# Kernel tuning notes

Hardware: AMD Instinct MI355X
Metric: run time of the kernel (lower is better)

## Reference

```python
"""Hybrid streaming-encoder residual block (DEPTH layers), chunk-causal.

Per layer (macaron layout, pre-RMSNorm, plain residual adds):
  h = h + 0.5 * SwiGLU_1(RMSNorm(h))
  h = h + W_out [ ChunkRelAttn(group A) || MultiScalePool(group B) ]   (parallel head groups,
        both fed by ONE combined input projection of RMSNorm(h))
  h = h + CrossAttn(RMSNorm(h), RMSNorm(mem))                          (4 heads, 256 memory tokens)
  h = h + 0.5 * SwiGLU_2(RMSNorm(h))
final RMSNorm.

Inputs:  x (BATCH, SEQ, D_MODEL) float32, mem (BATCH, 256, D_MODEL) float32, plus weights.
Output:  (BATCH, SEQ, D_MODEL).
"""
import jax, jax.numpy as jnp
from jax import lax

D_MODEL = 2048
BATCH = 16
SEQ = 2048
DEPTH = 1

CHUNK = 64
LEFT_CHUNKS = 8
BAND = (LEFT_CHUNKS + 1) * CHUNK

D_MIX = D_MODEL
D_ATTN = D_MIX // 2
ATTN_HEADS = 16
ATTN_HEAD_DIM = D_ATTN // ATTN_HEADS
REL_CLIP = 128
D_POOL = D_MIX - D_ATTN
POOL_WINDOWS = (2, 4, 8, 16)
N_POOL_GROUPS = len(POOL_WINDOWS)
POOL_GROUP_DIM = D_POOL // N_POOL_GROUPS
D_IN = 3 * D_ATTN + D_POOL

N_MEM = 256
CROSS_HEADS = 4
CROSS_HEAD_DIM = 128
D_CROSS = CROSS_HEADS * CROSS_HEAD_DIM

D_FF = ((8 * D_MODEL // 3) + 255) // 256 * 256
FFN_RES_WEIGHT = 0.5
EPS = 1e-6
NEG_INF = -1e30


def rmsnorm(x, g):
    xf = x.astype(jnp.float32)
    y = xf * lax.rsqrt(jnp.mean(xf * xf, axis=-1, keepdims=True) + EPS)
    return (y * g.astype(jnp.float32)).astype(x.dtype)


def swiglu(x, w_gate, w_up, w_down):
    return (jax.nn.silu(x @ w_gate) * (x @ w_up)) @ w_down


def chunk_rel_attention(q, k, v, rel_table):
    """q,k,v: (B, S, H, Dh). Each chunk of CHUNK queries attends to its own chunk and
    the LEFT_CHUNKS previous chunks (a BAND-long key band), plus a per-head learned bias
    indexed by the clipped relative distance (query pos - key pos)."""
    B, S, H, Dh = q.shape
    nc = S // CHUNK
    pad = LEFT_CHUNKS * CHUNK
    kp = jnp.pad(k, ((0, 0), (pad, 0), (0, 0), (0, 0)))
    vp = jnp.pad(v, ((0, 0), (pad, 0), (0, 0), (0, 0)))
    q_band = pad + jnp.arange(CHUNK)
    rel = q_band[:, None] - jnp.arange(BAND)[None, :]
    rel_idx = jnp.clip(rel, -REL_CLIP, REL_CLIP) + REL_CLIP
    bias = rel_table[:, rel_idx].astype(jnp.float32)
    scale = Dh ** -0.5
    qc = q.reshape(B, nc, CHUNK, H, Dh).transpose(1, 0, 2, 3, 4)

    def one_chunk(args):
        c, qb = args
        start = c * CHUNK
        kb = lax.dynamic_slice_in_dim(kp, start, BAND, axis=1)
        vb = lax.dynamic_slice_in_dim(vp, start, BAND, axis=1)
        s = jnp.einsum('bqhd,bkhd->bhqk', qb, kb).astype(jnp.float32) * scale + bias[None]
        valid = (start + jnp.arange(BAND)) >= pad
        s = jnp.where(valid[None, None, None, :], s, NEG_INF)
        p = jax.nn.softmax(s, axis=-1).astype(vb.dtype)
        return jnp.einsum('bhqk,bkhd->bqhd', p, vb)

    out = lax.map(one_chunk, (jnp.arange(nc), qc))
    return out.transpose(1, 0, 2, 3, 4).reshape(B, S, H * Dh)


def multiscale_pool(u, w_pool, pool_scale):
    """u: (B, S, D_POOL) split into N_POOL_GROUPS channel groups; group g takes the
    trailing mean over POOL_WINDOWS[g] frames (cumulative-sum form, fewer frames at the
    start) minus the frame itself, then a per-group linear map and per-channel scale."""
    B, S, _ = u.shape
    uf = u.astype(jnp.float32)
    cs = jnp.concatenate([jnp.zeros((B, 1, D_POOL), jnp.float32), jnp.cumsum(uf, axis=1)], axis=1)
    t = jnp.arange(S)
    diffs = []
    for g, w in enumerate(POOL_WINDOWS):
        lo = jnp.maximum(t + 1 - w, 0)
        count = (t + 1 - lo).astype(jnp.float32)
        csg = cs[..., g * POOL_GROUP_DIM:(g + 1) * POOL_GROUP_DIM]
        mean = (csg[:, 1:] - csg[:, lo]) / count[None, :, None]
        diffs.append(mean - uf[..., g * POOL_GROUP_DIM:(g + 1) * POOL_GROUP_DIM])
    d = jnp.stack(diffs, axis=2).astype(u.dtype)
    y = jnp.einsum('bsgc,gcd->bsgd', d, w_pool).reshape(B, S, D_POOL)
    return y * pool_scale


def memory_cross_attention(h, mem, w_cq, w_ckv, w_co):
    B, S, _ = h.shape
    q = (h @ w_cq).reshape(B, S, CROSS_HEADS, CROSS_HEAD_DIM)
    kv = mem @ w_ckv
    k = kv[..., :D_CROSS].reshape(B, N_MEM, CROSS_HEADS, CROSS_HEAD_DIM)
    v = kv[..., D_CROSS:].reshape(B, N_MEM, CROSS_HEADS, CROSS_HEAD_DIM)
    s = jnp.einsum('bshd,bmhd->bhsm', q, k).astype(jnp.float32) * (CROSS_HEAD_DIM ** -0.5)
    p = jax.nn.softmax(s, axis=-1).astype(v.dtype)
    o = jnp.einsum('bhsm,bmhd->bshd', p, v).reshape(B, S, D_CROSS)
    return o @ w_co


def setup_inputs(seed: int = 0) -> dict:
    key = jax.random.key(seed)
    ks = jax.random.split(key, 24)
    f32 = jnp.float32

    def w(k, shape, fan_in):
        return jax.random.normal(k, shape, f32) * (fan_in ** -0.5)

    def gain(k, shape):
        return 1.0 + 0.05 * jax.random.normal(k, shape, f32)

    L = DEPTH
    return {
        "x": jax.random.normal(ks[0], (BATCH, SEQ, D_MODEL), f32),
        "mem": jax.random.normal(ks[1], (BATCH, N_MEM, D_MODEL), f32),
        "ffn1_norm": gain(ks[2], (L, D_MODEL)),
        "ffn1_w_gate": w(ks[3], (L, D_MODEL, D_FF), D_MODEL),
        "ffn1_w_up": w(ks[4], (L, D_MODEL, D_FF), D_MODEL),
        "ffn1_w_down": w(ks[5], (L, D_FF, D_MODEL), D_FF),
        "mix_norm": gain(ks[6], (L, D_MODEL)),
        "w_in": w(ks[7], (L, D_MODEL, D_IN), D_MODEL),
        "rel_bias": 0.5 * jax.random.normal(ks[8], (L, ATTN_HEADS, 2 * REL_CLIP + 1), f32),
        "w_pool": w(ks[9], (L, N_POOL_GROUPS, POOL_GROUP_DIM, POOL_GROUP_DIM), POOL_GROUP_DIM),
        "pool_scale": gain(ks[10], (L, D_POOL)),
        "w_out": w(ks[11], (L, D_MIX, D_MODEL), D_MIX),
        "cross_norm": gain(ks[12], (L, D_MODEL)),
        "mem_norm": gain(ks[13], (L, D_MODEL)),
        "w_cq": w(ks[14], (L, D_MODEL, D_CROSS), D_MODEL),
        "w_ckv": w(ks[15], (L, D_MODEL, 2 * D_CROSS), D_MODEL),
        "w_co": w(ks[16], (L, D_CROSS, D_MODEL), D_CROSS),
        "ffn2_norm": gain(ks[17], (L, D_MODEL)),
        "ffn2_w_gate": w(ks[18], (L, D_MODEL, D_FF), D_MODEL),
        "ffn2_w_up": w(ks[19], (L, D_MODEL, D_FF), D_MODEL),
        "ffn2_w_down": w(ks[20], (L, D_FF, D_MODEL), D_FF),
        "final_norm": gain(ks[21], (D_MODEL,)),
    }


def reference(x, mem, ffn1_norm, ffn1_w_gate, ffn1_w_up, ffn1_w_down, mix_norm, w_in,
              rel_bias, w_pool, pool_scale, w_out, cross_norm, mem_norm, w_cq, w_ckv, w_co,
              ffn2_norm, ffn2_w_gate, ffn2_w_up, ffn2_w_down, final_norm):
    B, S, _ = x.shape
    h = x
    for l in range(DEPTH):
        h = h + FFN_RES_WEIGHT * swiglu(rmsnorm(h, ffn1_norm[l]), ffn1_w_gate[l], ffn1_w_up[l], ffn1_w_down[l])
        z = rmsnorm(h, mix_norm[l]) @ w_in[l]
        q = z[..., 0 * D_ATTN:1 * D_ATTN].reshape(B, S, ATTN_HEADS, ATTN_HEAD_DIM)
        k = z[..., 1 * D_ATTN:2 * D_ATTN].reshape(B, S, ATTN_HEADS, ATTN_HEAD_DIM)
        v = z[..., 2 * D_ATTN:3 * D_ATTN].reshape(B, S, ATTN_HEADS, ATTN_HEAD_DIM)
        u = z[..., 3 * D_ATTN:]
        y_attn = chunk_rel_attention(q, k, v, rel_bias[l])
        y_pool = multiscale_pool(u, w_pool[l], pool_scale[l])
        h = h + jnp.concatenate([y_attn, y_pool], axis=-1) @ w_out[l]
        h = h + memory_cross_attention(rmsnorm(h, cross_norm[l]), rmsnorm(mem, mem_norm[l]),
                                       w_cq[l], w_ckv[l], w_co[l])
        h = h + FFN_RES_WEIGHT * swiglu(rmsnorm(h, ffn2_norm[l]), ffn2_w_gate[l], ffn2_w_up[l], ffn2_w_down[l])
    return rmsnorm(h, final_norm)
```

## Files before the change

### kernel.hip

```cpp
#include <hip/hip_runtime.h>
#include <hip/hip_cooperative_groups.h>
#include <cstdio>
#include <cstdint>
namespace cg = cooperative_groups;

#define LAS __attribute__((address_space(3)))
typedef unsigned short bf16_t;
typedef short bf16x8 __attribute__((ext_vector_type(8)));
typedef float f32x4 __attribute__((ext_vector_type(4)));
typedef float f32x2 __attribute__((ext_vector_type(2)));
typedef unsigned u32x4 __attribute__((ext_vector_type(4)));
typedef unsigned u32x2 __attribute__((ext_vector_type(2)));

constexpr int BATCH = 16, SEQ = 2048, DM = 2048, MTOK = BATCH * SEQ;
constexpr int DFF = 5632, DIN = 4096, DATT = 1024, DPOOL = 1024, NMEM = 256, DCROSS = 512;
constexpr int NREL = 257;
constexpr float EPS = 1e-6f;
constexpr float LOG2E = 1.4426950408889634f;

constexpr size_t MiB = 1u << 20;
constexpr size_t WS_ROWSS = 0;
constexpr size_t WS_WGU1 = 1 * MiB, WS_WD1 = 45 * MiB, WS_WIN = 67 * MiB, WS_WP = 83 * MiB, WS_WOUT = 84 * MiB, WS_WCQ = 92 * MiB,
                 WS_WCKV = 94 * MiB, WS_WCO = 98 * MiB, WS_WGU2 = 100 * MiB, WS_WD2 = 144 * MiB;
constexpr size_t WS_HB = 166 * MiB;
constexpr size_t WS_ACT = 294 * MiB;
constexpr size_t WS_Z = 294 * MiB;
constexpr size_t WS_VT = 550 * MiB;
constexpr size_t WS_Y = 646 * MiB;
constexpr size_t WS_CQ = 646 * MiB, WS_CO = 678 * MiB;
constexpr size_t WS_DP = 774 * MiB;
constexpr size_t WS_MEMN = 838 * MiB;
constexpr size_t WS_KC = 854 * MiB;
constexpr size_t WS_VCT = 858 * MiB;
constexpr size_t WS_END = 862 * MiB;

#ifndef REP_G1NULL
#define REP_G1NULL 0
#endif
#ifndef REP_SYNC
#define REP_SYNC 0
#endif
#ifndef REP_G2
#define REP_G2 0
#endif
#ifndef REP_P0
#define REP_P0 1
#endif
#ifndef REP_G1
#define REP_G1 1
#endif
#ifndef REP_ATT
#define REP_ATT 1
#endif
#ifndef REP_G3
#define REP_G3 1
#endif
constexpr int LDS_BYTES = 147456;

__device__ __forceinline__ unsigned cvt_pk_bf16(float lo, float hi) { unsigned r; asm volatile("v_cvt_pk_bf16_f32 %0, %1, %2" : "=v"(r) : "v"(lo), "v"(hi)); return r; }
__device__ __forceinline__ float bf_lo(unsigned w) { return __uint_as_float(w << 16); }
__device__ __forceinline__ float bf_hi(unsigned w) { return __uint_as_float(w & 0xffff0000u); }
__device__ __forceinline__ float wave_sum(float v) {
#pragma unroll
    for (int o = 1; o < 64; o <<= 1) v += __shfl_xor(v, o);
    return v;
}

namespace pg8 {
constexpr int BM = 256, BK = 64, HALF = 128, HTB = HALF * BK * 2, STAGE_BYTES = 8 * HTB, NXCD = 8, WGM = 8;
__host__ __device__ __forceinline__ int lds_byte(int r, int c) { const int st = (r >> 4) * 2 + (c >> 5), rr = r & 15, cc = c & 31, ob = rr * 64 + cc * 2; return st * 1024 + (ob ^ (((ob >> 9) & 1) << 5)); }
__host__ __device__ __forceinline__ void stage_rc(int b, int& R, int& C) { const int st = b / 1024, sb = b % 1024, swz = sb ^ (((sb >> 9) & 1) << 5); R = (st >> 1) * 16 + swz / 64; C = (st & 1) * 32 + (swz % 64) / 2; }
__host__ __device__ __forceinline__ int perm32(int rho) { const int n = rho >> 4, i = rho & 15; return 8 * (i >> 2) + 4 * n + (i & 3); }

struct Unit { int pm, pn; };
struct Gemm { const bf16_t* A; const bf16_t* Bt; int lda, ldb, K, a_pn_step; };

struct StaticOrder {
    int nM, nN, nwg, G, c;
    __device__ void init(int M, int N, int G_, int c_) { nM = M / BM; nN = N / BM; nwg = nM * nN; G = G_; c = c_; }
    __device__ bool next(int i, Unit& u) const {
        const long L = (long)i * G + c; if (L >= nwg) return false;
        int wgid = (int)L; { const int q = nwg / NXCD, r = nwg % NXCD, xcd = wgid % NXCD, off = wgid / NXCD; wgid = (xcd < r ? xcd * (q + 1) : r * (q + 1) + (xcd - r) * q) + off; }
        const int nig = WGM * nN, gid = wgid / nig, fm = gid * WGM, gsz = (nM - fm) < WGM ? (nM - fm) : WGM;
        u.pm = fm + ((wgid % nig) % gsz); u.pn = (wgid % nig) / gsz; return true;
    }
};

struct EpiBf {
    bf16_t* O; int ldc; int col_off; const float* rowss; const float* colscale; int t_lo, t_hi, t_rows, t_cols; bf16_t* VT;
    __device__ __forceinline__ void operator()(const f32x4 (&acc)[2][2][4][2], const Unit& u, int wr, int wc, int fr, int fq) const {
        const int row0 = u.pm * BM + wr * 64 + fr, cl = wc * 32 + 8 * fq;
        const bool tr = (u.pn >= t_lo) && (u.pn < t_hi);
        f32x4 cs[2][2]; float rsv[8];
#pragma unroll
        for (int bj = 0; bj < 2; ++bj)
#pragma unroll
            for (int n = 0; n < 2; ++n) cs[bj][n] = colscale ? *(const f32x4*)(colscale + u.pn * BM + bj * HALF + cl + 4 * n) : (f32x4){1.f, 1.f, 1.f, 1.f};
#pragma unroll
        for (int i = 0; i < 8; ++i) rsv[i] = rowss ? rowss[row0 + (i >> 2) * HALF + (i & 3) * 16] : 0.f;
        asm volatile("" ::: "memory");
#pragma unroll
        for (int ai = 0; ai < 2; ++ai)
#pragma unroll
            for (int m = 0; m < 4; ++m) {
                const int row = row0 + ai * HALF + m * 16;
                const float rsc = rowss ? __builtin_amdgcn_rsqf(rsv[ai * 4 + m] * (1.0f / DM) + EPS) : 1.0f;
#pragma unroll
                for (int bj = 0; bj < 2; ++bj) {
                    const f32x4 v0 = acc[ai][bj][m][0] * rsc * cs[bj][0], v1 = acc[ai][bj][m][1] * rsc * cs[bj][1];
                    u32x4 w; w.x = cvt_pk_bf16(v0[0], v0[1]); w.y = cvt_pk_bf16(v0[2], v0[3]); w.z = cvt_pk_bf16(v1[0], v1[1]); w.w = cvt_pk_bf16(v1[2], v1[3]);
                    if (!tr) { *(u32x4*)(O + (size_t)row * ldc + col_off + u.pn * BM + bj * HALF + cl) = w; }
                    else {
                        const int cv = (u.pn - t_lo) * BM + bj * HALF + cl, b = row / t_rows, s = row - b * t_rows;
                        bf16_t* p = VT + ((size_t)b * t_cols + cv) * t_rows + s;
                        p[0] = (bf16_t)(w.x & 0xffffu); p[(size_t)t_rows] = (bf16_t)(w.x >> 16); p[(size_t)2 * t_rows] = (bf16_t)(w.y & 0xffffu); p[(size_t)3 * t_rows] = (bf16_t)(w.y >> 16);
                        p[(size_t)4 * t_rows] = (bf16_t)(w.z & 0xffffu); p[(size_t)5 * t_rows] = (bf16_t)(w.z >> 16); p[(size_t)6 * t_rows] = (bf16_t)(w.w & 0xffffu); p[(size_t)7 * t_rows] = (bf16_t)(w.w >> 16);
                    }
                }
            }
    }
};
__device__ __forceinline__ float silu_mul(float g, float u) { return g * __builtin_amdgcn_rcpf(1.0f + __expf(-g)) * u; }
struct EpiSwiglu {
    bf16_t* O; int ldc; const float* rowss;
    __device__ __forceinline__ void operator()(const f32x4 (&acc)[2][2][4][2], const Unit& u, int wr, int wc, int fr, int fq) const {
        const int row0 = u.pm * BM + wr * 64 + fr, cl = wc * 32 + 8 * fq;
        float rsv[8];
#pragma unroll
        for (int i = 0; i < 8; ++i) rsv[i] = rowss[row0 + (i >> 2) * HALF + (i & 3) * 16];
        asm volatile("" ::: "memory");
#pragma unroll
        for (int ai = 0; ai < 2; ++ai)
#pragma unroll
            for (int m = 0; m < 4; ++m) {
                const int row = row0 + ai * HALF + m * 16;
                const float rsc = __builtin_amdgcn_rsqf(rsv[ai * 4 + m] * (1.0f / DM) + EPS);
                const f32x4 g0 = acc[ai][0][m][0] * rsc, g1 = acc[ai][0][m][1] * rsc, u0 = acc[ai][1][m][0] * rsc, u1 = acc[ai][1][m][1] * rsc;
                u32x4 w;
                w.x = cvt_pk_bf16(silu_mul(g0[0], u0[0]), silu_mul(g0[1], u0[1])); w.y = cvt_pk_bf16(silu_mul(g0[2], u0[2]), silu_mul(g0[3], u0[3]));
                w.z = cvt_pk_bf16(silu_mul(g1[0], u1[0]), silu_mul(g1[1], u1[1])); w.w = cvt_pk_bf16(silu_mul(g1[2], u1[2]), silu_mul(g1[3], u1[3]));
                *(u32x4*)(O + (size_t)row * ldc + u.pn * HALF + cl) = w;
            }
    }
};
template <bool F32IN> struct EpiRes {
    const float* hin_f; bf16_t* hb; float* rowss_out; float alpha;
    static constexpr int DEPTH = F32IN ? 2 : 4, NV = F32IN ? 4 : 2;
    __device__ __forceinline__ void ld(f32x4 (&hv)[4], size_t off) const {
        if (F32IN) { hv[0] = *(const f32x4*)(hin_f + off); hv[1] = *(const f32x4*)(hin_f + off + 4); hv[2] = *(const f32x4*)(hin_f + off + HALF); hv[3] = *(const f32x4*)(hin_f + off + HALF + 4); }
        else { hv[0] = __builtin_bit_cast(f32x4, *(const u32x4*)(hb + off)); hv[1] = __builtin_bit_cast(f32x4, *(const u32x4*)(hb + off + HALF)); }
    }
    __device__ __forceinline__ void operator()(const f32x4 (&acc)[2][2][4][2], const Unit& u, int wr, int wc, int fr, int fq) const {
        const int row0 = u.pm * BM + wr * 64 + fr, cl = u.pn * BM + wc * 32 + 8 * fq;
        f32x4 hv[DEPTH][4];
#pragma unroll
        for (int gi = 0; gi < DEPTH; ++gi) ld(hv[gi], (size_t)(row0 + (gi >> 2) * HALF + (gi & 3) * 16) * DM + cl);
#pragma unroll
        for (int gi = 0; gi < 8; ++gi) {
            const int ai = gi >> 2, m = gi & 3, cb = gi % DEPTH;
            asm volatile("" ::: "memory");
            const int row = row0 + ai * HALF + m * 16; const size_t off = (size_t)row * DM + cl;
            float ss = 0.f;
            u32x4 wv[2];
#pragma unroll
            for (int bj = 0; bj < 2; ++bj) {
                f32x4 o0, o1;
                if (F32IN) { o0 = hv[cb][2 * bj]; o1 = hv[cb][2 * bj + 1]; }
                else { const u32x4 q = __builtin_bit_cast(u32x4, hv[cb][bj]); o0 = (f32x4){bf_lo(q.x), bf_hi(q.x), bf_lo(q.y), bf_hi(q.y)}; o1 = (f32x4){bf_lo(q.z), bf_hi(q.z), bf_lo(q.w), bf_hi(q.w)}; }
                const f32x4 h0 = o0 + acc[ai][bj][m][0] * alpha, h1 = o1 + acc[ai][bj][m][1] * alpha;
                ss += (h0[0] * h0[0] + h0[1] * h0[1]) + (h0[2] * h0[2] + h0[3] * h0[3]) + (h1[0] * h1[0] + h1[1] * h1[1]) + (h1[2] * h1[2] + h1[3] * h1[3]);
                wv[bj].x = cvt_pk_bf16(h0[0], h0[1]); wv[bj].y = cvt_pk_bf16(h0[2], h0[3]); wv[bj].z = cvt_pk_bf16(h1[0], h1[1]); wv[bj].w = cvt_pk_bf16(h1[2], h1[3]);
            }
            if (gi + DEPTH < 8) ld(hv[cb], (size_t)(row0 + ((gi + DEPTH) >> 2) * HALF + ((gi + DEPTH) & 3) * 16) * DM + cl);
            *(u32x4*)(hb + off) = wv[0]; *(u32x4*)(hb + off + HALF) = wv[1];
            ss += __shfl_xor(ss, 16); ss += __shfl_xor(ss, 32);
            if (rowss_out && fq == 0) unsafeAtomicAdd(rowss_out + row, ss);
        }
    }
};

struct EpiNull {
    __device__ __forceinline__ void operator()(const f32x4 (&acc)[2][2][4][2], const Unit& u, int wr, int wc, int fr, int fq) const {
#pragma unroll
        for (int ai = 0; ai < 2; ++ai)
#pragma unroll
            for (int bj = 0; bj < 2; ++bj)
#pragma unroll
                for (int m = 0; m < 4; ++m) asm volatile("" :: "v"(acc[ai][bj][m][0]), "v"(acc[ai][bj][m][1]));
    }
};

template <class Epi, bool ALIGN_EPI = true>
__device__ __forceinline__ void gemm_phase(LAS unsigned char* lds, const Gemm g, const StaticOrder& S, const Epi& E) {
    int tid_l = threadIdx.x; asm volatile("" : "+v"(tid_l));
    const int tid = tid_l, wid = __builtin_amdgcn_readfirstlane(tid >> 6), lane = tid & 63, wr = wid >> 2, wc = wid & 3, fr = lane & 15, fq = lane >> 4;
    const int K = g.K, nt = K / BK;
    unsigned voffA[2], voffB[2];
#pragma unroll
    for (int i = 0; i < 2; ++i) { int R, C; stage_rc(tid * 16 + i * 8192, R, C); const int Rb = (R & ~31) + perm32(R & 31);
        voffA[i] = (unsigned)(R * g.lda + C) * 2u; voffB[i] = (unsigned)(Rb * g.ldb + C) * 2u; }
    const size_t kstep = (size_t)(BK * 2);
    const size_t hstepA = (size_t)HALF * g.lda * 2, hstepB = (size_t)HALF * g.ldb * 2;
    const size_t tstepA = 2 * hstepA, tstepB = 2 * hstepB;
    const unsigned ldsw = (unsigned)wid * 1024u;
    const int aoff = lds_byte(wr * 64 + fr, fq * 8), boff = lds_byte(wc * 32 + fr, fq * 8);
#define PG8_SA(b, h) (((b) * 2 + (h)) * HTB)
#define PG8_SB(b, h) ((4 + (b) * 2 + (h)) * HTB)
#define PG8_STAGE(bufoff, gbase, voff) do { _Pragma("unroll") for (int _i = 0; _i < 2; ++_i) \
        __builtin_amdgcn_global_load_lds((const unsigned*)((const char*)(gbase) + (voff)[_i]), (LAS unsigned*)(lds + (bufoff) + ldsw + _i * 8192), 16, 0, 0); } while (0)
#define PG8_LDA(dst, b, h) do { _Pragma("unroll") for (int m = 0; m < 4; ++m) _Pragma("unroll") for (int k = 0; k < 2; ++k) dst[m][k] = *(const LAS bf16x8*)(lds + PG8_SA(b, h) + aoff + m * 2048 + k * 1024); } while (0)
#define PG8_LDB(dst, b, h) do { _Pragma("unroll") for (int n = 0; n < 2; ++n) _Pragma("unroll") for (int k = 0; k < 2; ++k) dst[n][k] = *(const LAS bf16x8*)(lds + PG8_SB(b, h) + boff + n * 2048 + k * 1024); } while (0)
#define PG8_MMA(ai, bj, At, Bt) do { __builtin_amdgcn_s_setprio(1); _Pragma("unroll") for (int m = 0; m < 4; ++m) _Pragma("unroll") for (int n = 0; n < 2; ++n) _Pragma("unroll") for (int k = 0; k < 2; ++k) \
        acc[ai][bj][m][n] = __builtin_amdgcn_mfma_f32_16x16x32_bf16(Bt[n][k], At[m][k], acc[ai][bj][m][n], 0, 0, 0); __builtin_amdgcn_s_setprio(0); } while (0)
#define PG8_WAIT_V(n) asm volatile("s_waitcnt vmcnt(" #n ")" ::: "memory")
#define PG8_WAIT_L(n) asm volatile("s_waitcnt lgkmcnt(" #n ")" ::: "memory")
#define PG8_BAR __builtin_amdgcn_s_barrier()
#define PG8_SCHED __builtin_amdgcn_sched_barrier(0)
    Unit cur, nxt; int ui = 0;
    if (!S.next(0, cur)) return;
    f32x4 acc[2][2][4][2];
#pragma unroll
    for (int a = 0; a < 2; ++a)
#pragma unroll
        for (int b = 0; b < 2; ++b)
#pragma unroll
            for (int m = 0; m < 4; ++m)
#pragma unroll
                for (int n = 0; n < 2; ++n) acc[a][b][m][n] = (f32x4){0.f, 0.f, 0.f, 0.f};
    bf16x8 At[4][2], B0[2][2], B1[2][2];
    const char* cA = (const char*)g.A + (size_t)cur.pm * tstepA + (size_t)cur.pn * g.a_pn_step; const char* cB = (const char*)g.Bt + (size_t)cur.pn * tstepB;
    PG8_STAGE(PG8_SB(0, 0), cB, voffB); PG8_STAGE(PG8_SB(0, 1), cB + hstepB, voffB); PG8_STAGE(PG8_SA(0, 0), cA, voffA); PG8_STAGE(PG8_SA(0, 1), cA + hstepA, voffA);
    if (wr == 1) PG8_BAR;
    PG8_WAIT_V(2); PG8_BAR;
    PG8_STAGE(PG8_SB(1, 0), cB + kstep, voffB); PG8_STAGE(PG8_SA(1, 0), cA + kstep, voffA); PG8_STAGE(PG8_SB(1, 1), cB + hstepB + kstep, voffB);
    PG8_WAIT_V(6); PG8_BAR;
    for (;;) {
        const bool has_next = S.next(ui + 1, nxt);
        const char* nA = has_next ? (const char*)g.A + (size_t)nxt.pm * tstepA + (size_t)nxt.pn * g.a_pn_step : cA; const char* nB = has_next ? (const char*)g.Bt + (size_t)nxt.pn * tstepB : cB;
        for (int t = 0; t < nt; t += 2) {
            const bool last = (t == nt - 2);
            const char* a1 = cA + (size_t)(t + 1) * kstep;
            const char* a2 = last ? nA : cA + (size_t)(t + 2) * kstep; const char* b2 = last ? nB : cB + (size_t)(t + 2) * kstep;
            const char* a3 = a2 + kstep; const char* b3 = b2 + kstep;
            PG8_LDB(B0, 0, 0); PG8_LDB(B1, 0, 1); PG8_SCHED; PG8_LDA(At, 0, 0); PG8_STAGE(PG8_SA(1, 1), a1 + hstepA, voffA);
            PG8_WAIT_V(8); PG8_WAIT_L(0); PG8_BAR; PG8_MMA(0, 0, At, B0); PG8_MMA(0, 1, At, B1); PG8_BAR; PG8_SCHED;
            PG8_LDA(At, 0, 1); PG8_STAGE(PG8_SB(0, 0), b2, voffB); PG8_STAGE(PG8_SB(0, 1), b2 + hstepB, voffB); PG8_STAGE(PG8_SA(0, 0), a2, voffA);
            PG8_WAIT_V(8); PG8_WAIT_L(0); PG8_BAR; PG8_MMA(1, 0, At, B0); PG8_MMA(1, 1, At, B1); PG8_BAR; PG8_SCHED;
            PG8_LDB(B0, 1, 0); PG8_LDB(B1, 1, 1); PG8_SCHED; PG8_LDA(At, 1, 0); PG8_STAGE(PG8_SA(0, 1), a2 + hstepA, voffA);
            PG8_WAIT_V(8); PG8_WAIT_L(0); PG8_BAR; PG8_MMA(0, 0, At, B0); PG8_MMA(0, 1, At, B1); PG8_BAR; PG8_SCHED;
            PG8_LDA(At, 1, 1); PG8_STAGE(PG8_SB(1, 0), b3, voffB); PG8_STAGE(PG8_SB(1, 1), b3 + hstepB, voffB); PG8_STAGE(PG8_SA(1, 0), a3, voffA);
            PG8_WAIT_V(8); PG8_WAIT_L(0); PG8_BAR; PG8_MMA(1, 0, At, B0); PG8_MMA(1, 1, At, B1); PG8_BAR; PG8_SCHED;
        }
        if constexpr (ALIGN_EPI) { if (wr == 0) PG8_BAR; }
        E(acc, cur, wr, wc, fr, fq);
        if (!has_next) break;
#pragma unroll
        for (int a = 0; a < 2; ++a)
#pragma unroll
            for (int b = 0; b < 2; ++b)
#pragma unroll
                for (int m = 0; m < 4; ++m)
#pragma unroll
                    for (int n = 0; n < 2; ++n) acc[a][b][m][n] = (f32x4){0.f, 0.f, 0.f, 0.f};
        cur = nxt; cA = nA; cB = nB; ++ui;
        if constexpr (ALIGN_EPI) { if (wr == 1) PG8_BAR; }
    }
    PG8_WAIT_V(0);
    if constexpr (!ALIGN_EPI) { if (wr == 0) PG8_BAR; }
    PG8_BAR;
#undef PG8_SA
#undef PG8_SB
#undef PG8_STAGE
#undef PG8_LDA
#undef PG8_LDB
#undef PG8_MMA
#undef PG8_WAIT_V
#undef PG8_WAIT_L
#undef PG8_BAR
#undef PG8_SCHED
}
}

template <int DH, bool BIAS, int NT, bool PF>
__device__ __forceinline__ void attn_wave32(const bf16_t* __restrict__ Qp, int ldq, const bf16_t* __restrict__ Kp, int ldk, const bf16_t* __restrict__ Vp, int ldv,
                                            bf16_t* __restrict__ Op, int ldo, int ntiles, float sc, const LAS float* tab, int rel_base, int lane) {
    constexpr int KS = DH / 32, DT = DH / 16;
    asm volatile("" : "+v"(lane));
    const int fr = lane & 15, fq = lane >> 4;
    bf16x8 qf[NT][KS];
#pragma unroll
    for (int nt = 0; nt < NT; ++nt)
#pragma unroll
        for (int ks = 0; ks < KS; ++ks) qf[nt][ks] = *(const bf16x8*)(Qp + (size_t)(nt * 16 + fr) * ldq + ks * 32 + fq * 8);
    f32x4 o[DT][NT];
#pragma unroll
    for (int dt = 0; dt < DT; ++dt)
#pragma unroll
        for (int nt = 0; nt < NT; ++nt) o[dt][nt] = (f32x4){0.f, 0.f, 0.f, 0.f};
    float mrun[NT], lrun[NT];
#pragma unroll
    for (int nt = 0; nt < NT; ++nt) { mrun[nt] = -1e30f; lrun[nt] = 0.f; }
    const bf16_t* kbase = Kp + (size_t)(8 * (fr >> 2) + (fr & 3)) * ldk + fq * 8;
    const bf16_t* vbase = Vp + (size_t)fr * ldv + fq * 8;
    bf16x8 kf[4][KS], vfA[DT][2], vfB[DT][2];
#define ATT_LOADK(tt) do { _Pragma("unroll") for (int mt = 0; mt < 4; ++mt) _Pragma("unroll") for (int ks = 0; ks < KS; ++ks) \
        kf[mt][ks] = *(const bf16x8*)(kbase + (size_t)((tt) * 64 + (mt >> 1) * 32 + 4 * (mt & 1)) * ldk + ks * 32); } while (0)
#define ATT_LOADV(dst, tt) do { _Pragma("unroll") for (int dt = 0; dt < DT; ++dt) _Pragma("unroll") for (int kb = 0; kb < 2; ++kb) \
        dst[dt][kb] = *(const bf16x8*)(vbase + (size_t)(dt * 16) * ldv + (tt) * 64 + kb * 32); } while (0)
#define ATT_BODY(t, vcur, vnext) do { \
        const int tn_ = ((t) + 1 < ntiles) ? (t) + 1 : (t); \
        if (PF) ATT_LOADV(vnext, tn_); else ATT_LOADK(t); \
        f32x4 s[4][NT]; \
        _Pragma("unroll") for (int mt = 0; mt < 4; ++mt) _Pragma("unroll") for (int nt = 0; nt < NT; ++nt) { s[mt][nt] = (f32x4){0.f, 0.f, 0.f, 0.f}; \
            _Pragma("unroll") for (int ks = 0; ks < KS; ++ks) s[mt][nt] = __builtin_amdgcn_mfma_f32_16x16x32_bf16(kf[mt][ks], qf[nt][ks], s[mt][nt], 0, 0, 0); } \
        if (PF) ATT_LOADK(tn_); \
        bf16x8 pf[NT][2]; \
        const int relt = rel_base - 64 * (t); \
        const bool cbias = BIAS && (relt - 63 >= 128); \
        _Pragma("unroll") for (int nt = 0; nt < NT; ++nt) { \
            float mloc = -1e30f; \
            _Pragma("unroll") for (int mt = 0; mt < 4; ++mt) _Pragma("unroll") for (int j = 0; j < 4; ++j) { \
                float v = s[mt][nt][j] * sc; \
                if (BIAS) { if (cbias) v += tab[256]; \
                    else { int rel = relt + (nt * 16 + fr) - ((mt >> 1) * 32 + 8 * fq + 4 * (mt & 1) + j); rel = rel < -128 ? -128 : (rel > 128 ? 128 : rel); v += tab[rel + 128]; } } \
                s[mt][nt][j] = v; mloc = fmaxf(mloc, v); } \
            mloc = fmaxf(mloc, __shfl_xor(mloc, 16)); mloc = fmaxf(mloc, __shfl_xor(mloc, 32)); \
            const float mnew = fmaxf(mrun[nt], mloc), alpha = __builtin_amdgcn_exp2f(mrun[nt] - mnew); \
            mrun[nt] = mnew; \
            float ls = 0.f; \
            _Pragma("unroll") for (int mt = 0; mt < 4; ++mt) _Pragma("unroll") for (int j = 0; j < 4; ++j) { const float p = __builtin_amdgcn_exp2f(s[mt][nt][j] - mnew); s[mt][nt][j] = p; ls += p; } \
            lrun[nt] = lrun[nt] * alpha + ls; \
            _Pragma("unroll") for (int dt = 0; dt < DT; ++dt) o[dt][nt] = o[dt][nt] * alpha; \
            _Pragma("unroll") for (int kb = 0; kb < 2; ++kb) { \
                u32x4 w; w.x = cvt_pk_bf16(s[2 * kb][nt][0], s[2 * kb][nt][1]); w.y = cvt_pk_bf16(s[2 * kb][nt][2], s[2 * kb][nt][3]); \
                w.z = cvt_pk_bf16(s[2 * kb + 1][nt][0], s[2 * kb + 1][nt][1]); w.w = cvt_pk_bf16(s[2 * kb + 1][nt][2], s[2 * kb + 1][nt][3]); \
                pf[nt][kb] = __builtin_bit_cast(bf16x8, w); } } \
        if (!PF) { asm volatile("" ::: "memory"); ATT_LOADV(vcur, t); } \
        _Pragma("unroll") for (int dt = 0; dt < DT; ++dt) _Pragma("unroll") for (int nt = 0; nt < NT; ++nt) _Pragma("unroll") for (int kb = 0; kb < 2; ++kb) \
            o[dt][nt] = __builtin_amdgcn_mfma_f32_16x16x32_bf16(vcur[dt][kb], pf[nt][kb], o[dt][nt], 0, 0, 0); \
    } while (0)
    if (PF) { ATT_LOADK(0); ATT_LOADV(vfA, 0);
#pragma nounroll
        for (int t = 0; t < ntiles; t += 2) {
            ATT_BODY(t, vfA, vfB);
            if (t + 1 < ntiles) ATT_BODY(t + 1, vfB, vfA);
        }
    } else {
#pragma nounroll
        for (int t = 0; t < ntiles; ++t) ATT_BODY(t, vfA, vfB);
    }
#undef ATT_BODY
#undef ATT_LOADK
#undef ATT_LOADV
#pragma unroll
    for (int nt = 0; nt < NT; ++nt) {
        float l = lrun[nt]; l += __shfl_xor(l, 16); l += __shfl_xor(l, 32);
        const float inv = 1.0f / l;
#pragma unroll
        for (int dt = 0; dt < DT; ++dt) {
            const f32x4 v = o[dt][nt] * inv; u32x2 w; w.x = cvt_pk_bf16(v[0], v[1]); w.y = cvt_pk_bf16(v[2], v[3]);
            *(u32x2*)(Op + (size_t)(nt * 16 + fr) * ldo + dt * 16 + 4 * fq) = w;
        }
    }
}

struct Params {
    const float* x; const float* mem;
    const float* ffn1_norm; const float* ffn1_wg; const float* ffn1_wu; const float* ffn1_wd;
    const float* mix_norm; const float* w_in; const float* rel_bias; const float* w_pool; const float* pool_scale; const float* w_out;
    const float* cross_norm; const float* mem_norm; const float* w_cq; const float* w_ckv; const float* w_co;
    const float* ffn2_norm; const float* ffn2_wg; const float* ffn2_wu; const float* ffn2_wd; const float* final_norm;
    float* out; unsigned char* ws;
};

__device__ __forceinline__ void p0_transpose_item(const float* __restrict__ W, int K, int N, bf16_t* __restrict__ WT, int mode, int row_off, const float* __restrict__ gain, LAS float* scr, int item, int lane) {
    const int nblk = N / 32, kb = item / nblk, nb = item - kb * nblk, k0 = 64 * kb, n0 = 32 * nb;
#pragma unroll 8
    for (int i = 0; i < 32; ++i) { const int kk = 2 * i + (lane >> 5); const float gk = gain ? gain[k0 + kk] : 1.0f; scr[kk * 33 + (lane & 31)] = W[(size_t)(k0 + kk) * N + n0 + (lane & 31)] * gk; }
    asm volatile("s_waitcnt lgkmcnt(0)" ::: "memory");
    const int c = lane & 7;
    const int d0 = (mode == 0) ? (row_off + n0) : ((n0 >> 7) * 256 + (n0 & 127) + (mode == 2 ? 128 : 0));
#pragma unroll
    for (int j = 0; j < 4; ++j) { const int n = (lane >> 3) + 8 * j; const LAS float* s = scr + (8 * c) * 33 + n;
        u32x4 o; o.x = cvt_pk_bf16(s[0 * 33], s[1 * 33]); o.y = cvt_pk_bf16(s[2 * 33], s[3 * 33]); o.z = cvt_pk_bf16(s[4 * 33], s[5 * 33]); o.w = cvt_pk_bf16(s[6 * 33], s[7 * 33]);
        *(u32x4*)(WT + (size_t)(d0 + n) * K + k0 + 8 * c) = o; }
    asm volatile("s_waitcnt lgkmcnt(0)" ::: "memory");
}

#define rowss ((float*)(P.ws + WS_ROWSS))
#define Wgu1 ((bf16_t*)(P.ws + WS_WGU1))
#define Wd1 ((bf16_t*)(P.ws + WS_WD1))
#define Win ((bf16_t*)(P.ws + WS_WIN))
#define Wp ((bf16_t*)(P.ws + WS_WP))
#define Wout ((bf16_t*)(P.ws + WS_WOUT))
#define Wcq ((bf16_t*)(P.ws + WS_WCQ))
#define Wckv ((bf16_t*)(P.ws + WS_WCKV))
#define Wco ((bf16_t*)(P.ws + WS_WCO))
#define Wgu2 ((bf16_t*)(P.ws + WS_WGU2))
#define Wd2 ((bf16_t*)(P.ws + WS_WD2))
#define HB ((bf16_t*)(P.ws + WS_HB))
#define ACT ((bf16_t*)(P.ws + WS_ACT))
#define Z ((bf16_t*)(P.ws + WS_Z))
#define VT ((bf16_t*)(P.ws + WS_VT))
#define Y ((bf16_t*)(P.ws + WS_Y))
#define CQ ((bf16_t*)(P.ws + WS_CQ))
#define CO ((bf16_t*)(P.ws + WS_CO))
#define DP ((bf16_t*)(P.ws + WS_DP))
#define MEMN ((bf16_t*)(P.ws + WS_MEMN))
#define KC ((bf16_t*)(P.ws + WS_KC))
#define VCT ((bf16_t*)(P.ws + WS_VCT))
__global__ void __launch_bounds__(512, 2) fwd_megakernel(Params P) {
    extern __shared__ __attribute__((aligned(16))) unsigned char lds_raw[];
    cg::grid_group grid = cg::this_grid();
    LAS unsigned char* lds = (LAS unsigned char*)lds_raw;
    const int tid = threadIdx.x, lane = tid & 63, wave = __builtin_amdgcn_readfirstlane(tid >> 6);
    const int G = gridDim.x, bx = blockIdx.x;
    const int gw = bx * 8 + wave, NGW = G * 8;
#define RUN_GEMM(EPI, gM, gN, gdesc, edesc) do { pg8::StaticOrder S_; S_.init((gM), (gN), G, bx); pg8::gemm_phase<EPI>(lds, (gdesc), S_, (edesc)); } while (0)

    for (int rep_ = 0; rep_ < REP_P0; ++rep_) {
        LAS float* scr = (LAS float*)(lds + wave * 16384);
        constexpr int I_G = (DM / 64) * (DFF / 32), I_D = (DFF / 64) * (DM / 32), I_IN = (DM / 64) * (DIN / 32), I_P = (256 / 64) * (256 / 32), I_O = (DM / 64) * (DM / 32),
                      I_CQ = (DM / 64) * (DCROSS / 32), I_CKV = (DM / 64) * (2 * DCROSS / 32), I_CO = (DCROSS / 64) * (DM / 32);
        constexpr int NITEMS = 4 * I_G + 2 * I_D + I_IN + 4 * I_P + I_O + I_CQ + I_CKV + I_CO;
        for (int it = gw; it < NITEMS; it += NGW) {
            int r = it;
            if (r < I_G) { p0_transpose_item(P.ffn1_wg, DM, DFF, Wgu1, 1, 0, P.ffn1_norm, scr, r, lane); continue; } r -= I_G;
            if (r < I_G) { p0_transpose_item(P.ffn1_wu, DM, DFF, Wgu1, 2, 0, P.ffn1_norm, scr, r, lane); continue; } r -= I_G;
            if (r < I_D) { p0_transpose_item(P.ffn1_wd, DFF, DM, Wd1, 0, 0, nullptr, scr, r, lane); continue; } r -= I_D;
            if (r < I_G) { p0_transpose_item(P.ffn2_wg, DM, DFF, Wgu2, 1, 0, P.ffn2_norm, scr, r, lane); continue; } r -= I_G;
            if (r < I_G) { p0_transpose_item(P.ffn2_wu, DM, DFF, Wgu2, 2, 0, P.ffn2_norm, scr, r, lane); continue; } r -= I_G;
            if (r < I_D) { p0_transpose_item(P.ffn2_wd, DFF, DM, Wd2, 0, 0, nullptr, scr, r, lane); continue; } r -= I_D;
            if (r < I_IN) { p0_transpose_item(P.w_in, DM, DIN, Win, 0, 0, P.mix_norm, scr, r, lane); continue; } r -= I_IN;
            if (r < 4 * I_P) { const int gi = r / I_P; p0_transpose_item(P.w_pool + (size_t)gi * 65536, 256, 256, Wp, 0, gi * 256, nullptr, scr, r - gi * I_P, lane); continue; } r -= 4 * I_P;
            if (r < I_O) { p0_transpose_item(P.w_out, DM, DM, Wout, 0, 0, nullptr, scr, r, lane); continue; } r -= I_O;
            if (r < I_CQ) { p0_transpose_item(P.w_cq, DM, DCROSS, Wcq, 0, 0, P.cross_norm, scr, r, lane); continue; } r -= I_CQ;
            if (r < I_CKV) { p0_transpose_item(P.w_ckv, DM, 2 * DCROSS, Wckv, 0, 0, nullptr, scr, r, lane); continue; } r -= I_CKV;
            p0_transpose_item(P.w_co, DCROSS, DM, Wco, 0, 0, nullptr, scr, r, lane);
        }
        for (int i = bx * 512 + tid; i < 4 * MTOK; i += G * 512) rowss[MTOK + i] = 0.f;
        for (int m = gw; m < MTOK; m += NGW) {
            const f32x4* xr = (const f32x4*)(P.x + (size_t)m * DM) + lane; u32x2* o8 = (u32x2*)(HB + (size_t)m * DM) + lane; float s = 0.f;
#pragma unroll
            for (int j = 0; j < 8; ++j) { const f32x4 v = xr[64 * j]; s += (v[0] * v[0] + v[1] * v[1]) + (v[2] * v[2] + v[3] * v[3]); u32x2 w; w.x = cvt_pk_bf16(v[0], v[1]); w.y = cvt_pk_bf16(v[2], v[3]); o8[64 * j] = w; }
            s = wave_sum(s); if (lane == 0) rowss[m] = s;
        }
        for (int m = gw; m < BATCH * NMEM; m += NGW) {
            const f32x4* xr = (const f32x4*)(P.mem + (size_t)m * DM) + lane; const f32x4* gr = (const f32x4*)P.mem_norm + lane; u32x2* o8 = (u32x2*)(MEMN + (size_t)m * DM) + lane;
            f32x4 v[8]; float s = 0.f;
#pragma unroll
            for (int j = 0; j < 8; ++j) { v[j] = xr[64 * j]; s += (v[j][0] * v[j][0] + v[j][1] * v[j][1]) + (v[j][2] * v[j][2] + v[j][3] * v[j][3]); }
            const float rs = __builtin_amdgcn_rsqf(wave_sum(s) * (1.0f / DM) + EPS);
#pragma unroll
            for (int j = 0; j < 8; ++j) { const f32x4 gg = gr[64 * j]; const f32x4 y = v[j] * rs * gg; u32x2 w; w.x = cvt_pk_bf16(y[0], y[1]); w.y = cvt_pk_bf16(y[2], y[3]); o8[64 * j] = w; }
        }
    }
    grid.sync();
    for (int rep_ = 0; rep_ < REP_G1; ++rep_)
    RUN_GEMM(pg8::EpiSwiglu, MTOK, 2 * DFF, (pg8::Gemm{HB, Wgu1, DM, DM, DM, 0}), (pg8::EpiSwiglu{ACT, DFF, rowss}));
    for (int rep_ = 0; rep_ < REP_G1NULL; ++rep_)
    RUN_GEMM(pg8::EpiNull, MTOK, 2 * DFF, (pg8::Gemm{HB, Wgu1, DM, DM, DM, 0}), (pg8::EpiNull{}));
    for (int rep_ = 0; rep_ < REP_SYNC; ++rep_) grid.sync();
    RUN_GEMM(pg8::EpiBf, BATCH * NMEM, 2 * DCROSS, (pg8::Gemm{MEMN, Wckv, DM, DM, DM, 0}), (pg8::EpiBf{KC, DCROSS, 0, nullptr, nullptr, 2, 4, NMEM, DCROSS, VCT}));
    grid.sync();
    for (int rep_ = 0; rep_ < REP_G2; ++rep_)
    RUN_GEMM(pg8::EpiRes<true>, MTOK, DM, (pg8::Gemm{ACT, Wd1, DFF, DFF, DFF, 0}), (pg8::EpiRes<true>{P.x, HB, nullptr, 0.5f}));
    RUN_GEMM(pg8::EpiRes<true>, MTOK, DM, (pg8::Gemm{ACT, Wd1, DFF, DFF, DFF, 0}), (pg8::EpiRes<true>{P.x, HB, rowss + 1 * MTOK, 0.5f}));
    grid.sync();
    for (int rep_ = 0; rep_ < REP_G3; ++rep_)
    RUN_GEMM(pg8::EpiBf, MTOK, DIN, (pg8::Gemm{HB, Win, DM, DM, DM, 0}), (pg8::EpiBf{Z, DIN, 0, rowss + 1 * MTOK, nullptr, 8, 12, SEQ, DATT, VT}));
    grid.sync();
    for (int rep_ = 0; rep_ < REP_ATT; ++rep_) {
        for (int task = gw; task < (MTOK / 64) * 4; task += NGW) {
            const int gi = task & 3, rt = task >> 2, sub = lane >> 5, cgi = lane & 31, w = 2 << gi;
            const int t0 = rt * 64 + sub * 32, tpos = t0 & (SEQ - 1);
            const bf16_t* up = Z + (size_t)t0 * DIN + 3 * DATT + gi * 256 + cgi * 8;
            bf16_t* dp = DP + (size_t)t0 * DPOOL + gi * 256 + cgi * 8;
            float sum[8];
#pragma unroll
            for (int e = 0; e < 8; ++e) sum[e] = 0.f;
            for (int i = 1; i < w; ++i) if (tpos - i >= 0) { const u32x4 v = *(const u32x4*)(up - (size_t)i * DIN);
                sum[0] += bf_lo(v.x); sum[1] += bf_hi(v.x); sum[2] += bf_lo(v.y); sum[3] += bf_hi(v.y); sum[4] += bf_lo(v.z); sum[5] += bf_hi(v.z); sum[6] += bf_lo(v.w); sum[7] += bf_hi(v.w); }
#pragma nounroll
            for (int r0 = 0; r0 < 32; r0 += 8) {
                u32x4 cv[8], ov[8];
#pragma unroll
                for (int j = 0; j < 8; ++j) cv[j] = *(const u32x4*)(up + (size_t)(r0 + j) * DIN);
#pragma unroll
                for (int j = 0; j < 8; ++j) { const int rr = r0 + j - w + 1; ov[j] = (tpos + rr >= 0) ? *(const u32x4*)(up + (ptrdiff_t)rr * DIN) : (u32x4){0u, 0u, 0u, 0u}; }
#pragma unroll
                for (int j = 0; j < 8; ++j) {
                    const u32x4 v = cv[j], q = ov[j];
                    const float cur[8] = {bf_lo(v.x), bf_hi(v.x), bf_lo(v.y), bf_hi(v.y), bf_lo(v.z), bf_hi(v.z), bf_lo(v.w), bf_hi(v.w)};
                    const float old[8] = {bf_lo(q.x), bf_hi(q.x), bf_lo(q.y), bf_hi(q.y), bf_lo(q.z), bf_hi(q.z), bf_lo(q.w), bf_hi(q.w)};
                    const int have = tpos + r0 + j + 1; const float inv = 1.0f / (float)(have < w ? have : w);
                    float d[8];
#pragma unroll
                    for (int e = 0; e < 8; ++e) { sum[e] += cur[e]; d[e] = sum[e] * inv - cur[e]; sum[e] -= old[e]; }
                    u32x4 o; o.x = cvt_pk_bf16(d[0], d[1]); o.y = cvt_pk_bf16(d[2], d[3]); o.z = cvt_pk_bf16(d[4], d[5]); o.w = cvt_pk_bf16(d[6], d[7]);
                    *(u32x4*)(dp + (size_t)(r0 + j) * DPOOL) = o;
                }
            }
        }
        LAS float* tab = (LAS float*)lds;
        for (int bh = bx; bh < BATCH * 16; bh += G) {
            const int b = bh >> 4, h = bh & 15;
            __syncthreads();
            for (int i = tid; i < NREL; i += 512) tab[i] = P.rel_bias[h * NREL + i] * LOG2E;
            __syncthreads();
#pragma nounroll
            for (int i = 0; i < 8; ++i) {
                const int c = i * 4 + (wave >> 1), half = wave & 1, j0 = c < 8 ? 8 - c : 0, kstart = (c - 8 + j0) * 64;
                const size_t qrow = (size_t)b * SEQ + c * 64 + half * 32;
#ifndef NO_ATT5
                attn_wave32<64, true, 2, true>(Z + qrow * DIN + h * 64, DIN, Z + ((size_t)b * SEQ + kstart) * DIN + DATT + h * 64, DIN,
                                      VT + ((size_t)b * DATT + h * 64) * SEQ + kstart, SEQ, Y + qrow * DM + h * 64, DM, 9 - j0, 0.125f * LOG2E, tab, half * 32 + (8 - j0) * 64, lane);
#endif
            }
        }
        __syncthreads();
    }
    grid.sync();
    RUN_GEMM(pg8::EpiBf, MTOK, DPOOL, (pg8::Gemm{DP, Wp, DPOOL, 256, 256, 512}), (pg8::EpiBf{Y, DM, DATT, nullptr, P.pool_scale, 0, 0, 1, 1, nullptr}));
    grid.sync();
    RUN_GEMM(pg8::EpiRes<false>, MTOK, DM, (pg8::Gemm{Y, Wout, DM, DM, DM, 0}), (pg8::EpiRes<false>{nullptr, HB, rowss + 2 * MTOK, 1.0f}));
    grid.sync();
    RUN_GEMM(pg8::EpiBf, MTOK, DCROSS, (pg8::Gemm{HB, Wcq, DM, DM, DM, 0}), (pg8::EpiBf{CQ, DCROSS, 0, rowss + 2 * MTOK, nullptr, 0, 0, 1, 1, nullptr}));
    grid.sync();
    {
        for (int it = bx; it < BATCH * 16; it += G) {
            const int b = it >> 4, sub = it & 15;
#pragma nounroll
            for (int r = 0; r < 4; ++r) {
                const int wu = r * 8 + wave, head = wu & 3, qblk = wu >> 2;
                const size_t qrow = (size_t)b * SEQ + sub * 128 + qblk * 16;
#ifndef NO_ATT9
                attn_wave32<128, false, 1, false>(CQ + qrow * DCROSS + head * 128, DCROSS, KC + (size_t)b * NMEM * DCROSS + head * 128, DCROSS,
                                        VCT + ((size_t)b * DCROSS + head * 128) * NMEM, NMEM, CO + qrow * DCROSS + head * 128, DCROSS, 4, 0.08838834764831845f * LOG2E, nullptr, 0, lane);
#endif
            }
        }
    }
    grid.sync();
    RUN_GEMM(pg8::EpiRes<false>, MTOK, DM, (pg8::Gemm{CO, Wco, DCROSS, DCROSS, DCROSS, 0}), (pg8::EpiRes<false>{nullptr, HB, rowss + 3 * MTOK, 1.0f}));
    grid.sync();
    RUN_GEMM(pg8::EpiSwiglu, MTOK, 2 * DFF, (pg8::Gemm{HB, Wgu2, DM, DM, DM, 0}), (pg8::EpiSwiglu{ACT, DFF, rowss + 3 * MTOK}));
    grid.sync();
    RUN_GEMM(pg8::EpiRes<false>, MTOK, DM, (pg8::Gemm{ACT, Wd2, DFF, DFF, DFF, 0}), (pg8::EpiRes<false>{nullptr, HB, rowss + 4 * MTOK, 0.5f}));
    grid.sync();
    {
        const float* rs4 = rowss + 4 * MTOK;
        for (int m = gw; m < MTOK; m += NGW) {
            const u32x2* hr = (const u32x2*)(HB + (size_t)m * DM) + lane; f32x4* xr = (f32x4*)(P.out + (size_t)m * DM) + lane; const f32x4* gr = (const f32x4*)P.final_norm + lane;
            const float rs = __builtin_amdgcn_rsqf(rs4[m] * (1.0f / DM) + EPS);
#pragma unroll
            for (int j = 0; j < 8; ++j) { const u32x2 q = hr[64 * j]; const f32x4 v = (f32x4){bf_lo(q.x), bf_hi(q.x), bf_lo(q.y), bf_hi(q.y)}; xr[64 * j] = v * rs * gr[64 * j]; }
        }
    }
#undef RUN_GEMM
}

extern "C" void kernel_launch(void* const* d_in, const int* in_sizes, int n_in, void* d_out, int out_size, void* d_ws, size_t ws_size, hipStream_t stream) {
    static int grid_blocks = 0;
    if (grid_blocks == 0) {
        if (n_in != 22 || in_sizes[0] != MTOK * DM || out_size != MTOK * DM || ws_size < WS_END) {
            fprintf(stderr, "kernel_launch: unexpected shapes (n_in %d, in0 %d, out %d, ws %zu)\n", n_in, n_in > 0 ? in_sizes[0] : -1, out_size, ws_size); grid_blocks = -1; return; }
        int dev = 0, cus = 0, per_cu = 0;
        hipGetDevice(&dev);
        hipDeviceGetAttribute(&cus, hipDeviceAttributeMultiprocessorCount, dev);
        if (hipFuncSetAttribute((const void*)fwd_megakernel, hipFuncAttributeMaxDynamicSharedMemorySize, LDS_BYTES) != hipSuccess) { fprintf(stderr, "kernel_launch: hipFuncSetAttribute failed\n"); grid_blocks = -1; return; }
        if (hipOccupancyMaxActiveBlocksPerMultiprocessor(&per_cu, (const void*)fwd_megakernel, 512, LDS_BYTES) != hipSuccess || per_cu < 1) { fprintf(stderr, "kernel_launch: occupancy query gave %d\n", per_cu); per_cu = 1; }
        (void)hipGetLastError();
        grid_blocks = cus * per_cu;
    }
    if (grid_blocks < 0) return;
    Params p{};
    const float* const* in = (const float* const*)d_in;
    p.x = in[0]; p.mem = in[1]; p.ffn1_norm = in[2]; p.ffn1_wg = in[3]; p.ffn1_wu = in[4]; p.ffn1_wd = in[5]; p.mix_norm = in[6]; p.w_in = in[7]; p.rel_bias = in[8];
    p.w_pool = in[9]; p.pool_scale = in[10]; p.w_out = in[11]; p.cross_norm = in[12]; p.mem_norm = in[13]; p.w_cq = in[14]; p.w_ckv = in[15]; p.w_co = in[16];
    p.ffn2_norm = in[17]; p.ffn2_wg = in[18]; p.ffn2_wu = in[19]; p.ffn2_wd = in[20]; p.final_norm = in[21];
    p.out = (float*)d_out; p.ws = (unsigned char*)d_ws;
    void* args[] = {&p};
    hipError_t e = hipLaunchCooperativeKernel((const void*)fwd_megakernel, dim3(grid_blocks), dim3(512), args, LDS_BYTES, stream);
    if (e != hipSuccess) fprintf(stderr, "cooperative launch failed: %s (grid %d)\n", hipGetErrorString(e), grid_blocks);
}
```

Baseline: 5.752 ms.

## Replace grid.sync with hierarchical per-XCD atomic barrier

After: 5.622 ms. -2.3%, faster.

```diff
diff --git a/kernel.hip b/kernel.hip
--- a/kernel.hip
+++ b/kernel.hip
@@ -20,6 +20,7 @@
 
 constexpr size_t MiB = 1u << 20;
 constexpr size_t WS_ROWSS = 0;
+constexpr size_t WS_BAR = 896 * 1024, WS_BAR_BYTES = 16384;
 constexpr size_t WS_WGU1 = 1 * MiB, WS_WD1 = 45 * MiB, WS_WIN = 67 * MiB, WS_WP = 83 * MiB, WS_WOUT = 84 * MiB, WS_WCQ = 92 * MiB,
                  WS_WCKV = 94 * MiB, WS_WCO = 98 * MiB, WS_WGU2 = 100 * MiB, WS_WD2 = 144 * MiB;
 constexpr size_t WS_HB = 166 * MiB;
@@ -364,6 +365,67 @@
     }
 }
 
+#define XB_TMO      128
+#define XB_XCNT(j)  (256  + 64 * (j))
+#define XB_XSUB(j)  (1280 + 64 * (j))
+#define XB_XGEN(j)  (2304 + 64 * (j))
+#define XB_TOP      3328
+#define XB_TOPGEN   3392
+#define XCD_BAR_WORDS 3456
+#define XB_SPIN_CAP (1u << 22)
+__device__ __forceinline__ unsigned xb_ld(unsigned* p)              { return __hip_atomic_load(p, __ATOMIC_RELAXED, __HIP_MEMORY_SCOPE_AGENT); }
+__device__ __forceinline__ unsigned xb_add(unsigned* p, unsigned v) { return __hip_atomic_fetch_add(p, v, __ATOMIC_RELAXED, __HIP_MEMORY_SCOPE_AGENT); }
+__device__ __forceinline__ unsigned xb_xcc_id() { return (unsigned)__builtin_amdgcn_s_getreg((3 << 11) | 20) & 0xFu; }
+#define XB_SPIN(cond, bar) do { unsigned _sp = 0; while (cond) { __builtin_amdgcn_s_sleep(1); \
+    if ((++_sp & 255u) == 0u) { if (xb_ld(&(bar)[XB_TMO])) break; if (_sp > XB_SPIN_CAP) { atomicAdd(&(bar)[XB_TMO], 1u); break; } } } } while (0)
+struct XcdBarrier { unsigned* bar; unsigned x; volatile LAS unsigned* st; };
+__device__ __forceinline__ XcdBarrier xcd_barrier_post(unsigned* bar, volatile LAS unsigned* st) {
+    XcdBarrier b; b.bar = bar; b.x = xb_xcc_id(); b.st = st;
+    if (threadIdx.x == 0) (void)xb_add(&bar[XB_XCNT(b.x)], 1u);
+    return b;
+}
+__device__ __forceinline__ void xcd_barrier_complete(unsigned* bar, unsigned x, unsigned& nloc, unsigned& nx) {
+    const unsigned G = gridDim.x * gridDim.y * gridDim.z;
+    unsigned sum, cnt, mine, sp = 0u;
+    for (;;) {
+        sum = 0u; cnt = 0u; mine = 0u;
+#pragma unroll
+        for (unsigned j = 0; j < 16; ++j) { const unsigned c = xb_ld(&bar[XB_XCNT(j)]); sum += c; cnt += (c > 0u) ? 1u : 0u; mine = (j == x) ? c : mine; }
+        if (sum == G) break;
+        __builtin_amdgcn_s_sleep(1);
+        if ((++sp & 255u) == 0u) { if (xb_ld(&bar[XB_TMO])) break; if (sp > XB_SPIN_CAP) { atomicAdd(&bar[XB_TMO], 1u); break; } }
+    }
+    nloc = mine > 0u ? mine : 1u; nx = cnt > 0u ? cnt : 1u;
+}
+__device__ __forceinline__ void xcd_barrier(const XcdBarrier& b) {
+    asm volatile("s_waitcnt vmcnt(0)" ::: "memory");
+    __syncthreads();
+    if (threadIdx.x == 0) {
+        unsigned* bar = b.bar;
+        __builtin_amdgcn_s_waitcnt(0);
+        unsigned nloc = b.st[0], nx = b.st[1];
+        if (nloc == 0u) { xcd_barrier_complete(bar, b.x, nloc, nx); b.st[0] = nloc; b.st[1] = nx; }
+        const unsigned old = xb_add(&bar[XB_XSUB(b.x)], 1u);
+        const unsigned gen = old / nloc;
+        if (old + 1u == (gen + 1u) * nloc) {
+            __builtin_amdgcn_fence(__ATOMIC_RELEASE, "agent");
+            asm volatile("s_waitcnt vmcnt(0)" ::: "memory");
+            const unsigned og = xb_add(&bar[XB_TOP], 1u);
+            const unsigned tg = og / nx;
+            if (og + 1u == (tg + 1u) * nx) xb_add(&bar[XB_TOPGEN], 1u);
+            else XB_SPIN(xb_ld(&bar[XB_TOPGEN]) == tg, bar);
+            __builtin_amdgcn_fence(__ATOMIC_ACQUIRE, "agent");
+            xb_add(&bar[XB_XGEN(b.x)], 1u);
+            asm volatile("s_waitcnt vmcnt(0)" ::: "memory");
+        } else {
+            XB_SPIN(xb_ld(&bar[XB_XGEN(b.x)]) == gen, bar);
+            __builtin_amdgcn_fence(__ATOMIC_ACQUIRE, "agent");
+            asm volatile("s_waitcnt vmcnt(0)" ::: "memory");
+        }
+    }
+    __syncthreads();
+}
+
 struct Params {
     const float* x; const float* mem;
     const float* ffn1_norm; const float* ffn1_wg; const float* ffn1_wu; const float* ffn1_wd;
@@ -416,6 +478,10 @@
     const int tid = threadIdx.x, lane = tid & 63, wave = __builtin_amdgcn_readfirstlane(tid >> 6);
     const int G = gridDim.x, bx = blockIdx.x;
     const int gw = bx * 8 + wave, NGW = G * 8;
+    volatile LAS unsigned* bst = (volatile LAS unsigned*)(lds + 131072 + 64);
+    if (tid < 2) bst[tid] = 0u;
+    __syncthreads();
+    const XcdBarrier xbar = xcd_barrier_post((unsigned*)(P.ws + WS_BAR), bst);
 #define RUN_GEMM(EPI, gM, gN, gdesc, edesc) do { pg8::StaticOrder S_; S_.init((gM), (gN), G, bx); pg8::gemm_phase<EPI>(lds, (gdesc), S_, (edesc)); } while (0)
 
     for (int rep_ = 0; rep_ < REP_P0; ++rep_) {
@@ -462,14 +528,14 @@
     RUN_GEMM(pg8::EpiNull, MTOK, 2 * DFF, (pg8::Gemm{HB, Wgu1, DM, DM, DM, 0}), (pg8::EpiNull{}));
     for (int rep_ = 0; rep_ < REP_SYNC; ++rep_) grid.sync();
     RUN_GEMM(pg8::EpiBf, BATCH * NMEM, 2 * DCROSS, (pg8::Gemm{MEMN, Wckv, DM, DM, DM, 0}), (pg8::EpiBf{KC, DCROSS, 0, nullptr, nullptr, 2, 4, NMEM, DCROSS, VCT}));
-    grid.sync();
+    xcd_barrier(xbar);
     for (int rep_ = 0; rep_ < REP_G2; ++rep_)
     RUN_GEMM(pg8::EpiRes<true>, MTOK, DM, (pg8::Gemm{ACT, Wd1, DFF, DFF, DFF, 0}), (pg8::EpiRes<true>{P.x, HB, nullptr, 0.5f}));
     RUN_GEMM(pg8::EpiRes<true>, MTOK, DM, (pg8::Gemm{ACT, Wd1, DFF, DFF, DFF, 0}), (pg8::EpiRes<true>{P.x, HB, rowss + 1 * MTOK, 0.5f}));
-    grid.sync();
+    xcd_barrier(xbar);
     for (int rep_ = 0; rep_ < REP_G3; ++rep_)
     RUN_GEMM(pg8::EpiBf, MTOK, DIN, (pg8::Gemm{HB, Win, DM, DM, DM, 0}), (pg8::EpiBf{Z, DIN, 0, rowss + 1 * MTOK, nullptr, 8, 12, SEQ, DATT, VT}));
-    grid.sync();
+    xcd_barrier(xbar);
     for (int rep_ = 0; rep_ < REP_ATT; ++rep_) {
         for (int task = gw; task < (MTOK / 64) * 4; task += NGW) {
             const int gi = task & 3, rt = task >> 2, sub = lane >> 5, cgi = lane & 31, w = 2 << gi;
@@ -520,13 +586,13 @@
         }
         __syncthreads();
     }
-    grid.sync();
+    xcd_barrier(xbar);
     RUN_GEMM(pg8::EpiBf, MTOK, DPOOL, (pg8::Gemm{DP, Wp, DPOOL, 256, 256, 512}), (pg8::EpiBf{Y, DM, DATT, nullptr, P.pool_scale, 0, 0, 1, 1, nullptr}));
-    grid.sync();
+    xcd_barrier(xbar);
     RUN_GEMM(pg8::EpiRes<false>, MTOK, DM, (pg8::Gemm{Y, Wout, DM, DM, DM, 0}), (pg8::EpiRes<false>{nullptr, HB, rowss + 2 * MTOK, 1.0f}));
-    grid.sync();
+    xcd_barrier(xbar);
     RUN_GEMM(pg8::EpiBf, MTOK, DCROSS, (pg8::Gemm{HB, Wcq, DM, DM, DM, 0}), (pg8::EpiBf{CQ, DCROSS, 0, rowss + 2 * MTOK, nullptr, 0, 0, 1, 1, nullptr}));
-    grid.sync();
+    xcd_barrier(xbar);
     {
         for (int it = bx; it < BATCH * 16; it += G) {
             const int b = it >> 4, sub = it & 15;
@@ -541,13 +607,13 @@
             }
         }
     }
-    grid.sync();
+    xcd_barrier(xbar);
     RUN_GEMM(pg8::EpiRes<false>, MTOK, DM, (pg8::Gemm{CO, Wco, DCROSS, DCROSS, DCROSS, 0}), (pg8::EpiRes<false>{nullptr, HB, rowss + 3 * MTOK, 1.0f}));
-    grid.sync();
+    xcd_barrier(xbar);
     RUN_GEMM(pg8::EpiSwiglu, MTOK, 2 * DFF, (pg8::Gemm{HB, Wgu2, DM, DM, DM, 0}), (pg8::EpiSwiglu{ACT, DFF, rowss + 3 * MTOK}));
-    grid.sync();
+    xcd_barrier(xbar);
     RUN_GEMM(pg8::EpiRes<false>, MTOK, DM, (pg8::Gemm{ACT, Wd2, DFF, DFF, DFF, 0}), (pg8::EpiRes<false>{nullptr, HB, rowss + 4 * MTOK, 0.5f}));
-    grid.sync();
+    xcd_barrier(xbar);
     {
         const float* rs4 = rowss + 4 * MTOK;
         for (int m = gw; m < MTOK; m += NGW) {
@@ -580,6 +646,7 @@
     p.w_pool = in[9]; p.pool_scale = in[10]; p.w_out = in[11]; p.cross_norm = in[12]; p.mem_norm = in[13]; p.w_cq = in[14]; p.w_ckv = in[15]; p.w_co = in[16];
     p.ffn2_norm = in[17]; p.ffn2_wg = in[18]; p.ffn2_wu = in[19]; p.ffn2_wd = in[20]; p.final_norm = in[21];
     p.out = (float*)d_out; p.ws = (unsigned char*)d_ws;
+    if (hipMemsetAsync((char*)d_ws + WS_BAR, 0, WS_BAR_BYTES, stream) != hipSuccess) { fprintf(stderr, "kernel_launch: memset of the barrier words failed\n"); return; }
     void* args[] = {&p};
     hipError_t e = hipLaunchCooperativeKernel((const void*)fwd_megakernel, dim3(grid_blocks), dim3(512), args, LDS_BYTES, stream);
     if (e != hipSuccess) fprintf(stderr, "cooperative launch failed: %s (grid %d)\n", hipGetErrorString(e), grid_blocks);
```
